# Optimization experiments

Measured on AMD Instinct MI355X. Metric: run time of the kernel, lower is better.

## Reference

```python
"""One inference step of a hybrid diffusion / flow-matching backbone (DEPTH post-norm layers).

Each layer: adaLN-modulated parallel token mixers (bidirectional chunkwise mLSTM + grouped
Fourier token mixing) merged by per-channel sigmoid gates and one output projection, DeepNorm
post-LayerNorm residual; then an adaLN-modulated SwiGLU FFN with DeepNorm post-LayerNorm residual.
Context tokens use c_ctx for modulation and read only context; latent tokens use c, and their
mLSTM scans start from the final context scan state of the same direction.

Inputs:
  x_prompt (BATCH, SEQ, D_MODEL)                      context tokens of new requests (group i)
  x_sample (DEC_BATCH, DEC_SEQ, D_MODEL)              noisy latent grid tokens (group ii), row = t // GRID_W
  c        (DEC_BATCH, D_MODEL)                       conditioning vectors of group ii
  state_C  (DEC_BATCH, DEPTH, 2, N_HEADS, DV, DQK)    cached final context mLSTM matrix memory
  state_n  (DEC_BATCH, DEPTH, 2, N_HEADS, DQK)        cached final context normaliser state
  state_m  (DEC_BATCH, DEPTH, 2, N_HEADS)             cached final context stabiliser state
  weights  (see setup_inputs)
Output tuple (y_prompt, y_sample, new_state_C, new_state_n, new_state_m):
  y_prompt    (BATCH, SEQ, D_MODEL)
  y_sample    (DEC_BATCH, DEC_SEQ, D_MODEL)
  new_state_C (BATCH, DEPTH, 2, N_HEADS, DV, DQK)
  new_state_n (BATCH, DEPTH, 2, N_HEADS, DQK)
  new_state_m (BATCH, DEPTH, 2, N_HEADS)
Direction axis: 0 = forward scan (state after the last context token),
                1 = backward scan (state after the first context token).
"""
import jax, jax.numpy as jnp
from jax import lax

D_MODEL = 1024
BATCH = 16
SEQ = 256
DEPTH = 4
DEC_BATCH = 8
DEC_SEQ = 1024

GRID_W = 64
N_HEADS = 4
DM = 2 * D_MODEL
DV = DM // N_HEADS
DQK = DV // 2
N_FGROUPS = 4
DF = D_MODEL
DG = DF // N_FGROUPS
D_FF = ((8 * D_MODEL // 3 + 255) // 256) * 256
CHUNK = 64
N_GATES = 4 * N_HEADS
ALPHA = (2 * DEPTH) ** 0.25
BETA = (8 * DEPTH) ** -0.25
LN_EPS = 1e-5

Q_END = N_HEADS * DQK
K_END = Q_END + N_HEADS * DQK
V_END = K_END + DM
O_END = V_END + DM
G_END = O_END + N_GATES
F_END = G_END + DF
GA_END = F_END + D_MODEL
N_IN = GA_END + D_MODEL
SPLITS = [Q_END, K_END, V_END, O_END, G_END, F_END, GA_END]


def layer_norm(x, g, b):
    xf = x.astype(jnp.float32)
    mu = xf.mean(-1, keepdims=True)
    var = jnp.square(xf - mu).mean(-1, keepdims=True)
    return ((xf - mu) * lax.rsqrt(var + LN_EPS) * g + b).astype(x.dtype)


def mlstm_chunkwise(q, k, v, ig, lf, C0, n0, m0):
    '''Stabilised mLSTM in chunkwise-parallel form.
    q, k: (B,H,S,DQK); v: (B,H,S,DV); ig (log input gate), lf (log forget gate): (B,H,S)
    C0: (B,H,DV,DQK); n0: (B,H,DQK); m0: (B,H). Returns h (B,H,S,DV) and final (C, n, m).'''
    B, H, S, _ = q.shape
    nc = S // CHUNK

    def to_chunks(t):
        return jnp.moveaxis(t.reshape(B, H, nc, CHUNK, *t.shape[3:]), 2, 0)

    causal = jnp.tril(jnp.ones((CHUNK, CHUNK), bool))

    def step(carry, xs):
        C, n, m = carry
        qc, kc, vc, ic, fc = xs
        b = jnp.cumsum(fc, axis=-1)
        a = b + m[..., None]
        d = jnp.where(causal, b[..., :, None] - b[..., None, :] + ic[..., None, :], -jnp.inf)
        mt = jnp.maximum(a, d.max(-1))
        w = jnp.exp(d - mt[..., None])
        inter = jnp.exp(a - mt)
        s = jnp.einsum('bhtd,bhsd->bhts', qc, kc) * w
        num = jnp.einsum('bhts,bhsv->bhtv', s, vc) + inter[..., None] * jnp.einsum('bhvd,bhtd->bhtv', C, qc)
        den = s.sum(-1) + inter * jnp.einsum('bhd,bhtd->bht', n, qc)
        h = num / jnp.maximum(jnp.abs(den), jnp.exp(-mt))[..., None]
        bl = b[..., -1]
        g = bl[..., None] - b + ic
        ml = jnp.maximum(bl + m, g.max(-1))
        decay = jnp.exp(bl + m - ml)
        wg = jnp.exp(g - ml[..., None])
        C_new = decay[..., None, None] * C + jnp.einsum('bhsv,bhsd->bhvd', vc * wg[..., None], kc)
        n_new = decay[..., None] * n + jnp.einsum('bhs,bhsd->bhd', wg, kc)
        return (C_new, n_new, ml), h

    (C, n, m), hs = lax.scan(step, (C0, n0, m0),
                             (to_chunks(q), to_chunks(k), to_chunks(v), to_chunks(ig), to_chunks(lf)))
    h = jnp.moveaxis(hs, 0, 2).reshape(B, H, S, DV)
    return h, (C, n, m)


def mlstm_bidir(q, k, v, gates, init):
    '''gates: (B,H,S,2,2) [direction, (input, forget)]; init: per-direction (C, n, m).
    Sums the forward and backward scan outputs; returns final states per direction.'''
    hs, finals = [], []
    for d in range(2):
        ig = gates[..., d, 0]
        lf = jax.nn.log_sigmoid(gates[..., d, 1])
        if d == 0:
            h, fin = mlstm_chunkwise(q, k, v, ig, lf, *init[d])
        else:
            h, fin = mlstm_chunkwise(jnp.flip(q, 2), jnp.flip(k, 2), jnp.flip(v, 2),
                                     jnp.flip(ig, 2), jnp.flip(lf, 2), *init[d])
            h = jnp.flip(h, 2)
        hs.append(h)
        finals.append(fin)
    return hs[0] + hs[1], finals


def fourier_seq(u):
    '''Context: real part of the 2-D DFT over (positions, group channels). u: (B,S,DF).'''
    B, S, _ = u.shape
    ug = u.astype(jnp.float32).reshape(B, S, N_FGROUPS, DG)
    return jnp.fft.fftn(ug, axes=(1, 3), norm='ortho').real.reshape(B, S, DF).astype(u.dtype)


def fourier_grid(u):
    '''Latent: real part of the DFT over (grid rows, grid columns, group channels). u: (B,S,DF).'''
    B, S, _ = u.shape
    rows = S // GRID_W
    ug = u.astype(jnp.float32).reshape(B, rows, GRID_W, N_FGROUPS, DG)
    return jnp.fft.fftn(ug, axes=(1, 2, 4), norm='ortho').real.reshape(B, S, DF).astype(u.dtype)


def mixer(h, l, p, init, fourier_fn):
    B, S, _ = h.shape
    proj = h @ p['w_in'][l]
    q, k, v, o, gt, uf, ga, gb = jnp.split(proj, SPLITS, axis=-1)

    def heads(t, dim):
        return t.reshape(B, S, N_HEADS, dim).transpose(0, 2, 1, 3).astype(jnp.float32)

    qh = heads(q, DQK)
    kh = heads(k, DQK) * DQK ** -0.5
    vh = heads(v, DV)
    gates = (gt + p['b_gate'][l]).astype(jnp.float32).reshape(B, S, 2, 2, N_HEADS).transpose(0, 4, 1, 2, 3)
    h_m, finals = mlstm_bidir(qh, kh, vh, gates, init)
    hf = h_m.transpose(0, 2, 1, 3)
    mu = hf.mean(-1, keepdims=True)
    var = jnp.square(hf - mu).mean(-1, keepdims=True)
    hn = (hf - mu) * lax.rsqrt(var + LN_EPS) * p['mh_gain'][l].reshape(N_HEADS, DV)
    og = jax.nn.sigmoid(o.reshape(B, S, N_HEADS, DV).astype(jnp.float32))
    y_a = (hn * og).reshape(B, S, DM).astype(h.dtype) @ p['w_branch_a'][l]
    y_b = fourier_fn(uf) @ p['w_branch_b'][l]
    merged = jax.nn.sigmoid(ga) * y_a + jax.nn.sigmoid(gb) * y_b
    return merged @ p['w_out'][l], finals


def trunk_layer(x, mod, l, p, init, fourier_fn):
    sh1, sc1, g1, sh2, sc2, g2 = jnp.split(mod, 6, axis=-1)
    h = x * (1 + sc1) + sh1
    out, finals = mixer(h, l, p, init, fourier_fn)
    x = layer_norm(ALPHA * x + g1 * out, p['ln_gain'][l, 0], p['ln_bias'][l, 0])
    h2 = x * (1 + sc2) + sh2
    a, u = jnp.split(h2 @ p['w_ffn_in'][l], 2, axis=-1)
    f = (jax.nn.silu(a) * u) @ p['w_ffn_out'][l]
    x = layer_norm(ALPHA * x + g2 * f, p['ln_gain'][l, 1], p['ln_bias'][l, 1])
    return x, finals


def setup_inputs(seed: int = 0) -> dict:
    key = jax.random.key(seed)
    ks = jax.random.split(key, 20)

    def nrm(k, shape, scale):
        return jax.random.normal(k, shape, jnp.float32) * scale

    x_prompt = nrm(ks[0], (BATCH, SEQ, D_MODEL), 1.0)
    x_sample = nrm(ks[1], (DEC_BATCH, DEC_SEQ, D_MODEL), 1.0)
    c = nrm(ks[2], (DEC_BATCH, D_MODEL), 1.0)
    state_C = nrm(ks[3], (DEC_BATCH, DEPTH, 2, N_HEADS, DV, DQK), 0.1)
    state_n = nrm(ks[4], (DEC_BATCH, DEPTH, 2, N_HEADS, DQK), 0.1)
    state_m = jax.random.uniform(ks[5], (DEC_BATCH, DEPTH, 2, N_HEADS), jnp.float32, 0.0, 2.0)
    c_ctx = nrm(ks[6], (D_MODEL,), 1.0)
    w_mod = nrm(ks[7], (DEPTH, D_MODEL, 6 * D_MODEL), D_MODEL ** -0.5)
    b_mod = nrm(ks[8], (DEPTH, 6 * D_MODEL), 0.02)
    w_in = nrm(ks[9], (DEPTH, D_MODEL, N_IN), D_MODEL ** -0.5)
    gate_base = jnp.array([0.0, 3.0], jnp.float32).reshape(1, 1, 2, 1)
    b_gate = (gate_base + nrm(ks[10], (DEPTH, 2, 2, N_HEADS), 0.1)).reshape(DEPTH, N_GATES)
    mh_gain = 1.0 + nrm(ks[11], (DEPTH, DM), 0.02)
    w_branch_a = nrm(ks[12], (DEPTH, DM, D_MODEL), DM ** -0.5)
    w_branch_b = nrm(ks[13], (DEPTH, DF, D_MODEL), DF ** -0.5)
    w_out = nrm(ks[14], (DEPTH, D_MODEL, D_MODEL), BETA * D_MODEL ** -0.5)
    ln_gain = 1.0 + nrm(ks[15], (DEPTH, 2, D_MODEL), 0.02)
    ln_bias = nrm(ks[16], (DEPTH, 2, D_MODEL), 0.02)
    w_ffn_in = nrm(ks[17], (DEPTH, D_MODEL, 2 * D_FF), D_MODEL ** -0.5)
    w_ffn_out = nrm(ks[18], (DEPTH, D_FF, D_MODEL), BETA * D_FF ** -0.5)
    return {'x_prompt': x_prompt, 'x_sample': x_sample, 'c': c,
            'state_C': state_C, 'state_n': state_n, 'state_m': state_m,
            'c_ctx': c_ctx, 'w_mod': w_mod, 'b_mod': b_mod, 'w_in': w_in, 'b_gate': b_gate,
            'mh_gain': mh_gain, 'w_branch_a': w_branch_a, 'w_branch_b': w_branch_b, 'w_out': w_out,
            'ln_gain': ln_gain, 'ln_bias': ln_bias, 'w_ffn_in': w_ffn_in, 'w_ffn_out': w_ffn_out}


def reference(x_prompt, x_sample, c, state_C, state_n, state_m, c_ctx, w_mod, b_mod, w_in, b_gate,
              mh_gain, w_branch_a, w_branch_b, w_out, ln_gain, ln_bias, w_ffn_in, w_ffn_out):
    p = {'w_in': w_in, 'b_gate': b_gate, 'mh_gain': mh_gain, 'w_branch_a': w_branch_a,
         'w_branch_b': w_branch_b, 'w_out': w_out, 'ln_gain': ln_gain, 'ln_bias': ln_bias,
         'w_ffn_in': w_ffn_in, 'w_ffn_out': w_ffn_out}
    f32 = jnp.float32
    bp = x_prompt.shape[0]
    zero_state = (jnp.zeros((bp, N_HEADS, DV, DQK), f32), jnp.zeros((bp, N_HEADS, DQK), f32),
                  jnp.zeros((bp, N_HEADS), f32))
    xp = x_prompt
    xs = x_sample
    new_C, new_n, new_m = [], [], []
    for l in range(DEPTH):
        mod_ctx = (jax.nn.silu(c_ctx) @ w_mod[l] + b_mod[l])[None, None, :]
        xp, fin = trunk_layer(xp, mod_ctx, l, p, (zero_state, zero_state), fourier_seq)
        new_C.append(jnp.stack([fin[0][0], fin[1][0]], axis=1))
        new_n.append(jnp.stack([fin[0][1], fin[1][1]], axis=1))
        new_m.append(jnp.stack([fin[0][2], fin[1][2]], axis=1))
        mod_lat = (jax.nn.silu(c) @ w_mod[l] + b_mod[l])[:, None, :]
        init_lat = tuple((state_C[:, l, d].astype(f32), state_n[:, l, d].astype(f32),
                          state_m[:, l, d].astype(f32)) for d in range(2))
        xs, _ = trunk_layer(xs, mod_lat, l, p, init_lat, fourier_grid)
    new_state_C = jnp.stack(new_C, axis=1)
    new_state_n = jnp.stack(new_n, axis=1)
    new_state_m = jnp.stack(new_m, axis=1)
    return (xp, xs, new_state_C, new_state_n, new_state_m)
```

## Files before the change

kernel.hip:

```cpp
#include <hip/hip_runtime.h>
#include <hip/hip_cooperative_groups.h>
#include <cstdio>
#ifndef ONE_LAUNCH
#define ONE_LAUNCH 1
#endif
namespace cg = cooperative_groups;

typedef unsigned short bf16_t;
using bf16x8 = __attribute__((ext_vector_type(8))) short;
using f32x16 = __attribute__((ext_vector_type(16))) float;
using f32x4 = __attribute__((ext_vector_type(4))) float;
#define DI __device__ __forceinline__
#define MFMA32(a, b, c) __builtin_amdgcn_mfma_f32_32x32x16_bf16((a), (b), (c), 0, 0, 0)
#define MFMA16(a, b, c) __builtin_amdgcn_mfma_f32_16x16x32_bf16((a), (b), (c), 0, 0, 0)

constexpr int NTOK = 12288, NCTX = 4096;
constexpr int NINP = 9344;
constexpr int DFF = 2816;
constexpr float ALPHA = 1.6817928305074290f;
constexpr float LN_EPS = 1e-5f;

constexpr size_t SZ_WIN = (size_t)NINP * 1024 * 2, SZ_WA = 1024ull * 2048 * 2, SZ_WB = 1024ull * 1024 * 2, SZ_WO = SZ_WB,
                 SZ_WF1 = 5632ull * 1024 * 2, SZ_WF2 = 1024ull * 2816 * 2;
constexpr size_t WS_WIN = 0, WS_WA = WS_WIN + SZ_WIN, WS_WB = WS_WA + SZ_WA, WS_WO = WS_WB + SZ_WB, WS_WF1 = WS_WO + SZ_WO,
                 WS_WF2 = WS_WF1 + SZ_WF1, SZ_SLOT = WS_WF2 + SZ_WF2;
constexpr size_t OFF_BC = 2 * SZ_SLOT;
constexpr size_t OFF_A256 = OFF_BC + 512 * 256 * 2;
constexpr size_t OFF_A1024 = OFF_A256 + 256 * 512 * 2;
constexpr size_t OFF_MODP = OFF_A1024 + 1024ull * 2048 * 2;
constexpr size_t OFF_MOD = OFF_MODP + 8ull * 4 * 9 * 6144 * 4;
constexpr size_t OFF_XRES = OFF_MOD + 4ull * 9 * 6144 * 4;
constexpr size_t OFF_HMOD = OFF_XRES + (size_t)NTOK * 1024 * 4;
constexpr size_t OFF_FB = OFF_HMOD;
constexpr size_t OFF_Q = OFF_HMOD + (size_t)NTOK * 1024 * 2;
constexpr size_t OFF_MERGED = OFF_Q;
constexpr size_t OFF_K = OFF_Q + (size_t)NTOK * 1024 * 2;
constexpr size_t OFF_KT = OFF_K + (size_t)NTOK * 1024 * 2;
constexpr size_t OFF_VT = OFF_KT + 16ull * 4 * 256 * 256 * 2;
constexpr size_t OFF_OG = OFF_VT + (size_t)NTOK * 2048 * 2;
constexpr size_t OFF_FF = OFF_OG;
constexpr size_t OFF_UF = OFF_OG + (size_t)NTOK * 2048 * 2;
constexpr size_t OFF_GA = OFF_UF + (size_t)NTOK * 1024 * 2;
constexpr size_t OFF_GB = OFF_GA + (size_t)NTOK * 1024 * 2;
constexpr size_t OFF_GATES = OFF_GB + (size_t)NTOK * 1024 * 2;
constexpr size_t SZ_SC = 2ull * 4 * NTOK * 4;
constexpr size_t OFF_BETA = OFF_GATES + (size_t)NTOK * 16 * 4;
constexpr size_t OFF_MM = OFF_BETA + SZ_SC;
constexpr size_t OFF_EMT = OFF_MM + SZ_SC;
constexpr size_t OFF_WFIN = OFF_EMT + SZ_SC;
constexpr size_t OFF_H0 = OFF_WFIN + SZ_SC;
constexpr size_t OFF_TT = OFF_H0 + (size_t)NTOK * 2048 * 2;
constexpr size_t OFF_PRELN = OFF_TT;
constexpr size_t OFF_HN = OFF_TT + (size_t)NTOK * 2048 * 2;
constexpr size_t OFF_VTC = OFF_HN + (size_t)NTOK * 2048 * 2;
constexpr size_t OFF_C0T = OFF_VTC + 16ull * 2048 * 256 * 2;
constexpr size_t OFF_BAR = OFF_C0T + 64ull * 512 * 256 * 2;
constexpr size_t WS_TOTAL = OFF_BAR + 16384;
constexpr size_t VT_LAT = 16ull * 2048 * 256;
constexpr size_t TT_LAT = 16ull * 4 * 256 * 512;

constexpr size_t OUT_NEWC = (size_t)NTOK * 1024;
constexpr size_t OUT_NEWN = OUT_NEWC + 16ull * 4 * 2 * 4 * 512 * 256;
constexpr size_t OUT_NEWM = OUT_NEWN + 16ull * 4 * 2 * 4 * 256;

constexpr int SMEM_BYTES = 73728;

struct Params {
  const float *x_prompt, *x_sample, *c, *state_C, *state_n, *state_m, *c_ctx, *w_mod, *b_mod, *w_in, *b_gate, *mh_gain,
      *w_a, *w_b, *w_out, *ln_gain, *ln_bias, *w_f1, *w_f2;
  float* out;
  unsigned char* ws;
};

typedef unsigned u32x4 __attribute__((ext_vector_type(4)));
DI u32x4 gld16(const void* p) { u32x4 r; asm volatile("global_load_dwordx4 %0, %1, off" : "=&v"(r) : "v"(p) : "memory"); return r; }
DI unsigned f2bf(float x) { unsigned r; asm("v_cvt_pk_bf16_f32 %0, %1, %1" : "=v"(r) : "v"(x)); return r & 0xffffu; }
DI unsigned pack2(float a, float b) { unsigned r; asm("v_cvt_pk_bf16_f32 %0, %1, %2\n\ts_nop 1" : "=v"(r) : "v"(a), "v"(b)); return r; }
DI float bf2f(unsigned h) { return __uint_as_float(h << 16); }
DI float sigmoidf_(float x) { return 1.f / (1.f + __expf(-x)); }
DI float logsigmoidf_(float x) { return fminf(x, 0.f) - log1pf(__expf(-fabsf(x))); }
DI int mod_index(int tok) { return tok < NCTX ? 0 : 1 + ((tok - NCTX) >> 10); }
DI int tid_() { int t = threadIdx.x; asm volatile("" : "+v"(t)); return t; }
DI int bid_() { int b = blockIdx.x; asm volatile("" : "+s"(b)); return b; }
DI int vblock() { return bid_(); }

DI void tile_decode(int t, int MT, int NT, int& mt, int& nt) {
  const int per_sc = MT * 8;
  const int sc = t / per_sc;
  const int w = t - sc * per_sc;
  int ncols = NT - sc * 8; ncols = ncols > 8 ? 8 : ncols;
  const int per_sr = 8 * ncols;
  const int sr = w / per_sr;
  const int j = w - sr * per_sr;
  mt = sr * 8 + (j & 7);
  nt = sc * 8 + (j >> 3);
}

template <bool KSCALE>
DI void gemm_mainloop(f32x16 (&acc)[2][2], const bf16_t* __restrict__ A, int lda, const bf16_t* __restrict__ B, int ldb, int K,
                      const float* __restrict__ kscale, unsigned char* smem) {
  const int tid = tid_(), lane = tid & 63, wave = tid >> 6;
  const int wm = wave >> 1, wn = wave & 1, r = lane & 31, h = lane >> 5;
  const int lrow = tid >> 3, lkc = tid & 7;
  const bf16_t* ga = A + (size_t)lrow * lda + lkc * 8;
  const bf16_t* gb = B + (size_t)lrow * ldb + lkc * 8;
  u32x4 a0[4], b0[4], a1[4], b1[4];
  const int KT = K >> 6;
#define GL(sa_, sb_, k0)                                                                            \
  {                                                                                                 \
    _Pragma("unroll") for (int i = 0; i < 4; ++i) {                                                 \
      sa_[i] = gld16(ga + (size_t)(32 * i) * lda + (k0));                                           \
      sb_[i] = gld16(gb + (size_t)(32 * i) * ldb + (k0));                                           \
    }                                                                                               \
  }
#define GW8(sa_, sb_) asm volatile("s_waitcnt vmcnt(8)" : "+v"(sa_[0]), "+v"(sa_[1]), "+v"(sa_[2]), "+v"(sa_[3]), "+v"(sb_[0]), "+v"(sb_[1]), "+v"(sb_[2]), "+v"(sb_[3]) : : "memory")
#define GW0(sa_, sb_) asm volatile("s_waitcnt vmcnt(0)" : "+v"(sa_[0]), "+v"(sa_[1]), "+v"(sa_[2]), "+v"(sa_[3]), "+v"(sb_[0]), "+v"(sb_[1]), "+v"(sb_[2]), "+v"(sb_[3]) : : "memory")
#define ST(sa_, sb_, buf, k0)                                                                       \
  {                                                                                                 \
    if (KSCALE) {                                                                                   \
      const float4 s0 = *(const float4*)(kscale + (k0) + lkc * 8);                                  \
      const float4 s1 = *(const float4*)(kscale + (k0) + lkc * 8 + 4);                              \
      _Pragma("unroll") for (int i = 0; i < 4; ++i) {                                               \
        u32x4 v = sb_[i];                                                                           \
        v.x = pack2(bf2f(v.x & 0xffffu) * s0.x, bf2f(v.x >> 16) * s0.y);                            \
        v.y = pack2(bf2f(v.y & 0xffffu) * s0.z, bf2f(v.y >> 16) * s0.w);                            \
        v.z = pack2(bf2f(v.z & 0xffffu) * s1.x, bf2f(v.z >> 16) * s1.y);                            \
        v.w = pack2(bf2f(v.w & 0xffffu) * s1.z, bf2f(v.w >> 16) * s1.w);                            \
        sb_[i] = v;                                                                                 \
      }                                                                                             \
    }                                                                                               \
    unsigned char* sa__ = smem + (buf) * 36864;                                                     \
    unsigned char* sb__ = sa__ + 18432;                                                             \
    _Pragma("unroll") for (int i = 0; i < 4; ++i) {                                                 \
      *(u32x4*)(sa__ + (lrow + 32 * i) * 144 + lkc * 16) = sa_[i];                                  \
      *(u32x4*)(sb__ + (lrow + 32 * i) * 144 + lkc * 16) = sb_[i];                                  \
    }                                                                                               \
  }
#define COMPUTE(buf)                                                                                                          \
  {                                                                                                                           \
    const unsigned char* sa = smem + (buf) * 36864;                                                                           \
    const unsigned char* sb = sa + 18432;                                                                                     \
    _Pragma("unroll") for (int ks = 0; ks < 4; ++ks) {                                                                        \
      bf16x8 af[2], bfr[2];                                                                                                   \
      _Pragma("unroll") for (int mt = 0; mt < 2; ++mt) af[mt] = *(const bf16x8*)(sa + (wm * 64 + mt * 32 + r) * 144 + ks * 32 + h * 16);  \
      _Pragma("unroll") for (int nt = 0; nt < 2; ++nt) bfr[nt] = *(const bf16x8*)(sb + (wn * 64 + nt * 32 + r) * 144 + ks * 32 + h * 16); \
      _Pragma("unroll") for (int mt = 0; mt < 2; ++mt)                                                                        \
        _Pragma("unroll") for (int nt = 0; nt < 2; ++nt) acc[mt][nt] = MFMA32(af[mt], bfr[nt], acc[mt][nt]);                  \
    }                                                                                                                         \
  }
  GL(a0, b0, 0);
  GL(a1, b1, 64);
  GW8(a0, b0);
  ST(a0, b0, 0, 0);
  __syncthreads();
  for (int kt = 0; kt < KT; kt += 2) {
    { const int kn = kt + 2 < KT ? kt + 2 : KT - 1; GL(a0, b0, kn * 64); }
    COMPUTE(0);
    GW8(a1, b1);
    ST(a1, b1, 1, (kt + 1) * 64);
    __syncthreads();
    { const int kn = kt + 3 < KT ? kt + 3 : KT - 1; GL(a1, b1, kn * 64); }
    COMPUTE(1);
    GW8(a0, b0);
    { const int kn = kt + 2 < KT ? kt + 2 : KT - 1; ST(a0, b0, 0, kn * 64); }
    __syncthreads();
  }
  GW0(a1, b1);
#undef GL
#undef GW8
#undef GW0
#undef ST
#undef COMPUTE
}

DI void gemm192_mainloop(f32x16 (&acc)[3][2], const bf16_t* __restrict__ A, int lda, const bf16_t* __restrict__ B, int ldb, int K,
                         unsigned char* smem) {
  const int tid = tid_(), lane = tid & 63, wave = tid >> 6;
  const int wm = wave >> 1, wn = wave & 1, r = lane & 31, h = lane >> 5;
  const int lrow = tid >> 2, lkc = tid & 3;
  const bf16_t* ga = A + (size_t)lrow * lda + lkc * 8;
  const bf16_t* gb = B + (size_t)lrow * ldb + lkc * 8;
  u32x4 a0[3], b0[2], a1[3], b1[2];
  const int KT = K >> 5;
#define GL(sa_, sb_, k0)                                                                            \
  {                                                                                                 \
    _Pragma("unroll") for (int i = 0; i < 3; ++i) sa_[i] = gld16(ga + (size_t)(64 * i) * lda + (k0));  \
    _Pragma("unroll") for (int i = 0; i < 2; ++i) sb_[i] = gld16(gb + (size_t)(64 * i) * ldb + (k0));  \
  }
#define GW5(sa_, sb_) asm volatile("s_waitcnt vmcnt(5)" : "+v"(sa_[0]), "+v"(sa_[1]), "+v"(sa_[2]), "+v"(sb_[0]), "+v"(sb_[1]) : : "memory")
#define GW0(sa_, sb_) asm volatile("s_waitcnt vmcnt(0)" : "+v"(sa_[0]), "+v"(sa_[1]), "+v"(sa_[2]), "+v"(sb_[0]), "+v"(sb_[1]) : : "memory")
#define ST(sa_, sb_, buf)                                                                           \
  {                                                                                                 \
    unsigned char* sa__ = smem + (buf) * 25600;                                                     \
    unsigned char* sb__ = sa__ + 15360;                                                             \
    _Pragma("unroll") for (int i = 0; i < 3; ++i) *(u32x4*)(sa__ + (lrow + 64 * i) * 80 + lkc * 16) = sa_[i];  \
    _Pragma("unroll") for (int i = 0; i < 2; ++i) *(u32x4*)(sb__ + (lrow + 64 * i) * 80 + lkc * 16) = sb_[i];  \
  }
#define COMPUTE(buf)                                                                                                          \
  {                                                                                                                           \
    const unsigned char* sa = smem + (buf) * 25600;                                                                           \
    const unsigned char* sb = sa + 15360;                                                                                     \
    _Pragma("unroll") for (int ks = 0; ks < 2; ++ks) {                                                                        \
      bf16x8 af[3], bfr[2];                                                                                                   \
      _Pragma("unroll") for (int mt = 0; mt < 3; ++mt) af[mt] = *(const bf16x8*)(sa + (wm * 96 + mt * 32 + r) * 80 + ks * 32 + h * 16);   \
      _Pragma("unroll") for (int nt = 0; nt < 2; ++nt) bfr[nt] = *(const bf16x8*)(sb + (wn * 64 + nt * 32 + r) * 80 + ks * 32 + h * 16);  \
      _Pragma("unroll") for (int mt = 0; mt < 3; ++mt)                                                                        \
        _Pragma("unroll") for (int nt = 0; nt < 2; ++nt) acc[mt][nt] = MFMA32(af[mt], bfr[nt], acc[mt][nt]);                  \
    }                                                                                                                         \
  }
  GL(a0, b0, 0);
  GL(a1, b1, 32);
  GW5(a0, b0);
  ST(a0, b0, 0);
  __syncthreads();
  for (int kt = 0; kt < KT; kt += 2) {
    { const int kn = kt + 2 < KT ? kt + 2 : KT - 1; GL(a0, b0, kn * 32); }
    COMPUTE(0);
    GW5(a1, b1);
    ST(a1, b1, 1);
    __syncthreads();
    { const int kn = kt + 3 < KT ? kt + 3 : KT - 1; GL(a1, b1, kn * 32); }
    COMPUTE(1);
    GW5(a0, b0);
    ST(a0, b0, 0);
    __syncthreads();
  }
  GW0(a1, b1);
#undef GL
#undef GW5
#undef GW0
#undef ST
#undef COMPUTE
}
DI void acc_zero3(f32x16 (&acc)[3][2]) {
#pragma unroll
  for (int a = 0; a < 3; ++a)
#pragma unroll
    for (int b = 0; b < 2; ++b)
#pragma unroll
      for (int i = 0; i < 16; ++i) acc[a][b][i] = 0.f;
}
#define RW3(mt, i) (wm_ * 96 + (mt) * 32 + ((i) & 3) + 8 * ((i) >> 2) + 4 * hh_)

DI void acc_zero(f32x16 (&acc)[2][2]) {
#pragma unroll
  for (int a = 0; a < 2; ++a)
#pragma unroll
    for (int b = 0; b < 2; ++b)
#pragma unroll
      for (int i = 0; i < 16; ++i) acc[a][b][i] = 0.f;
}

#define EPI_VARS const int tid_e_ = tid_(), lane_ = tid_e_ & 63, wave_ = tid_e_ >> 6, wm_ = wave_ >> 1, wn_ = wave_ & 1, rr_ = lane_ & 31, hh_ = lane_ >> 5
#define RW(mt, i) (wm_ * 64 + (mt) * 32 + ((i) & 3) + 8 * ((i) >> 2) + 4 * hh_)
#define CL(nt) (wn_ * 64 + (nt) * 32 + rr_)

template <int MODE>
DI void store_tile_bf16(const f32x16 (&acc)[2][2], bf16_t* __restrict__ dst, int ld, unsigned char* smem) {
  EPI_VARS;
#pragma unroll
  for (int mt = 0; mt < 2; ++mt)
#pragma unroll
    for (int nt = 0; nt < 2; ++nt)
#pragma unroll
      for (int i = 0; i < 16; ++i) {
        float v = acc[mt][nt][i];
        if (MODE == 1) v = sigmoidf_(v);
        *(unsigned short*)(smem + RW(mt, i) * 272 + CL(nt) * 2) = (unsigned short)f2bf(v);
      }
  __syncthreads();
#pragma unroll
  for (int i = 0; i < 8; ++i) {
    const int row = (tid_e_ >> 4) + 16 * i, ch = tid_e_ & 15;
    const u32x4 x = *(const u32x4*)(smem + row * 272 + ch * 16);
    *(u32x4*)(dst + (size_t)row * ld + ch * 8) = x;
  }
  __syncthreads();
}

DI void convert_tile(const float* __restrict__ src, int nsrc, int K, bf16_t* __restrict__ dst, int kt, int ntile, int maptype, unsigned char* smem) {
  float* tile = (float*)smem;
  const int tid = tid_(), tx = tid & 63, ty = tid >> 6;
  const int np = ntile * 64 + tx;
  int sc;
  if (maptype == 0) sc = np;
  else if (maptype == 1) sc = np < 6144 ? np : (np < 9216 ? np + 16 : (np < 9232 ? 6144 + (np - 9216) : -1));
  else { const int g = np >> 6, w = np & 63; sc = w < 32 ? g * 32 + w : 2816 + g * 32 + (w - 32); }
  __syncthreads();
#pragma unroll
  for (int i = 0; i < 16; ++i) {
    const int ky = ty + 4 * i;
    tile[ky * 65 + tx] = sc >= 0 ? src[(size_t)(kt * 64 + ky) * nsrc + sc] : 0.f;
  }
  __syncthreads();
#pragma unroll
  for (int i = 0; i < 2; ++i) {
    const int id = tid + 256 * i, nrow = id >> 3, kc = id & 7;
    uint4 v;
    v.x = pack2(tile[(kc * 8 + 0) * 65 + nrow], tile[(kc * 8 + 1) * 65 + nrow]);
    v.y = pack2(tile[(kc * 8 + 2) * 65 + nrow], tile[(kc * 8 + 3) * 65 + nrow]);
    v.z = pack2(tile[(kc * 8 + 4) * 65 + nrow], tile[(kc * 8 + 5) * 65 + nrow]);
    v.w = pack2(tile[(kc * 8 + 6) * 65 + nrow], tile[(kc * 8 + 7) * 65 + nrow]);
    *(uint4*)(dst + (size_t)(ntile * 64 + nrow) * K + kt * 64 + kc * 8) = v;
  }
}

DI void convert_layer(const Params& P, int l, unsigned char* smem) {
  unsigned char* slot = P.ws + (size_t)(l & 1) * SZ_SLOT;
  constexpr int T0 = 146 * 16, T1 = T0 + 16 * 32, T2 = T1 + 16 * 16, T3 = T2 + 16 * 16, T4 = T3 + 88 * 16, T5 = T4 + 16 * 44;
  for (int it = bid_(); it < T5; it += gridDim.x) {
    if (it < T0) convert_tile(P.w_in + (size_t)l * 1024 * 9232, 9232, 1024, (bf16_t*)(slot + WS_WIN), it & 15, it >> 4, 1, smem);
    else if (it < T1) { const int j = it - T0; convert_tile(P.w_a + (size_t)l * 2048 * 1024, 1024, 2048, (bf16_t*)(slot + WS_WA), j & 31, j >> 5, 0, smem); }
    else if (it < T2) { const int j = it - T1; convert_tile(P.w_b + (size_t)l * 1024 * 1024, 1024, 1024, (bf16_t*)(slot + WS_WB), j & 15, j >> 4, 0, smem); }
    else if (it < T3) { const int j = it - T2; convert_tile(P.w_out + (size_t)l * 1024 * 1024, 1024, 1024, (bf16_t*)(slot + WS_WO), j & 15, j >> 4, 0, smem); }
    else if (it < T4) { const int j = it - T3; convert_tile(P.w_f1 + (size_t)l * 1024 * 5632, 5632, 1024, (bf16_t*)(slot + WS_WF1), j & 15, j >> 4, 2, smem); }
    else { const int j = it - T4; convert_tile(P.w_f2 + (size_t)l * 2816 * 1024, 1024, 2816, (bf16_t*)(slot + WS_WF2), j % 44, j / 44, 0, smem); }
  }
}

DI void phase_setup(const Params& P, unsigned char* smem) {
  const int tid = tid_();
  convert_layer(P, 0, smem);
  {
    bf16_t* BC = (bf16_t*)(P.ws + OFF_BC);
    bf16_t* A256 = (bf16_t*)(P.ws + OFF_A256);
    bf16_t* A1024 = (bf16_t*)(P.ws + OFF_A1024);
    const int total = 131072 + 131072 + 2097152;
    for (int e = bid_() * 256 + tid; e < total; e += gridDim.x * 256) {
      if (e < 131072) {
        const int n = e >> 8, k = e & 255, cs = n >> 8, ch = n & 255;
        const float ph = (float)((ch * k) & 255) * (1.f / 128.f);
        BC[e] = (bf16_t)f2bf(cs ? sinpif(ph) : cospif(ph));
      } else if (e < 262144) {
        const int e2 = e - 131072, m = e2 >> 9, k = e2 & 511, cs = k >> 8, p = k & 255;
        const float ph = (float)((m * p) & 255) * (1.f / 128.f);
        A256[e2] = (bf16_t)f2bf(cs ? -sinpif(ph) : cospif(ph));
      } else {
        const int e2 = e - 262144, m = e2 >> 11, k = e2 & 2047, cs = k >> 10, p = k & 1023;
        const int r1 = m >> 6, c1 = m & 63, r2 = p >> 6, c2 = p & 63;
        const float ph = (float)((4 * r1 * r2 + c1 * c2) & 63) * (1.f / 32.f);
        A1024[e2] = (bf16_t)f2bf(cs ? -sinpif(ph) : cospif(ph));
      }
    }
  }
  {
    float4* X = (float4*)(P.ws + OFF_XRES);
    const float4* xp = (const float4*)P.x_prompt;
    const float4* xs = (const float4*)P.x_sample;
    const int n4p = NCTX * 256, n4 = NTOK * 256;
    for (int e = bid_() * 256 + tid; e < n4; e += gridDim.x * 256) X[e] = e < n4p ? xp[e] : xs[e - n4p];
  }
  {
    float* MODP = (float*)(P.ws + OFF_MODP);
    float* red = (float*)smem;
    const int lane = tid & 63, w = tid >> 6;
    for (int it = bid_(); it < 8 * 4 * 24; it += gridDim.x) {
      const int nc = it % 24, l = (it / 24) & 3, ks = it / 96;
      float4 a[9];
#pragma unroll
      for (int j = 0; j < 9; ++j) a[j] = make_float4(0.f, 0.f, 0.f, 0.f);
      const int kb = ks * 128 + w * 32;
      const float* wp = P.w_mod + ((size_t)l * 1024 + kb) * 6144 + nc * 256 + lane * 4;
      for (int k = 0; k < 32; ++k) {
        const float4 wv = *(const float4*)(wp + (size_t)k * 6144);
#pragma unroll
        for (int j = 0; j < 9; ++j) {
          float cv = j == 0 ? P.c_ctx[kb + k] : P.c[(j - 1) * 1024 + kb + k];
          cv = cv * sigmoidf_(cv);
          a[j].x += cv * wv.x; a[j].y += cv * wv.y; a[j].z += cv * wv.z; a[j].w += cv * wv.w;
        }
      }
      __syncthreads();
#pragma unroll
      for (int j = 0; j < 9; ++j) *(float4*)(red + (w * 9 + j) * 256 + lane * 4) = a[j];
      __syncthreads();
      for (int e = tid; e < 9 * 256; e += 256) {
        const int j = e >> 8, n = e & 255;
        const float s = red[(0 * 9 + j) * 256 + n] + red[(1 * 9 + j) * 256 + n] + red[(2 * 9 + j) * 256 + n] + red[(3 * 9 + j) * 256 + n];
        MODP[((size_t)(ks * 4 + l) * 9 + j) * 6144 + nc * 256 + n] = s;
      }
    }
  }
}

DI void phase_modreduce(const Params& P) {
  const float* MODP = (const float*)(P.ws + OFF_MODP);
  float* MOD = (float*)(P.ws + OFF_MOD);
  const int total = 4 * 9 * 6144;
  for (int e = bid_() * 256 + tid_(); e < total; e += gridDim.x * 256) {
    const int n = e % 6144, l = e / (9 * 6144);
    float s = P.b_mod[l * 6144 + n];
#pragma unroll
    for (int ks = 0; ks < 8; ++ks) s += MODP[(size_t)ks * total + e];
    MOD[e] = s;
  }
}

DI void phase_modulate0(const Params& P) {
  const float* MOD = (const float*)(P.ws + OFF_MOD);
  const float4* X = (const float4*)(P.ws + OFF_XRES);
  uint2* H = (uint2*)(P.ws + OFF_HMOD);
  for (int e = bid_() * 256 + tid_(); e < NTOK * 256; e += gridDim.x * 256) {
    const int tok = e >> 8, n = (e & 255) * 4;
    const float* m = MOD + (size_t)mod_index(tok) * 6144;
    const float4 x = X[e];
    const float4 sh = *(const float4*)(m + n), sc = *(const float4*)(m + 1024 + n);
    uint2 o;
    o.x = pack2(x.x * (1.f + sc.x) + sh.x, x.y * (1.f + sc.y) + sh.y);
    o.y = pack2(x.z * (1.f + sc.z) + sh.z, x.w * (1.f + sc.w) + sh.w);
    H[e] = o;
  }
}

DI void phase_gemm_in(const Params& P, int l, unsigned char* smem) {
  const bf16_t* H = (const bf16_t*)(P.ws + OFF_HMOD);
  const bf16_t* W = (const bf16_t*)(P.ws + (size_t)(l & 1) * SZ_SLOT + WS_WIN);
  bf16_t* Q = (bf16_t*)(P.ws + OFF_Q);
  bf16_t* Kn = (bf16_t*)(P.ws + OFF_K);
  bf16_t* KT = (bf16_t*)(P.ws + OFF_KT);
  bf16_t* VT = (bf16_t*)(P.ws + OFF_VT);
  bf16_t* VTC = (bf16_t*)(P.ws + OFF_VTC);
  bf16_t* OG = (bf16_t*)(P.ws + OFF_OG);
  bf16_t* UF = (bf16_t*)(P.ws + OFF_UF);
  bf16_t* GA = (bf16_t*)(P.ws + OFF_GA);
  bf16_t* GB = (bf16_t*)(P.ws + OFF_GB);
  float* GATES = (float*)(P.ws + OFF_GATES);
  for (int t = vblock(); t < 96 * 73; t += gridDim.x) {
    int mtile, ntile;
    tile_decode(t, 96, 73, mtile, ntile);
    const int m0 = mtile * 128, n0 = ntile * 128;
    f32x16 acc[2][2];
    acc_zero(acc);
    gemm_mainloop<false>(acc, H + (size_t)m0 * 1024, 1024, W + (size_t)n0 * 1024, 1024, 1024, nullptr, smem);
    EPI_VARS;
    if (ntile < 8 || (ntile >= 32 && ntile < 72)) {
      bf16_t* dst; int ld, cb; bool sg;
      if (ntile < 8) { dst = Q; ld = 1024; cb = n0; sg = false; }
      else if (ntile < 48) { dst = OG; ld = 2048; cb = n0 - 4096; sg = true; }
      else if (ntile < 56) { dst = UF; ld = 1024; cb = n0 - 6144; sg = false; }
      else if (ntile < 64) { dst = GA; ld = 1024; cb = n0 - 7168; sg = true; }
      else { dst = GB; ld = 1024; cb = n0 - 8192; sg = true; }
      if (sg) store_tile_bf16<1>(acc, dst + (size_t)m0 * ld + cb, ld, smem);
      else store_tile_bf16<0>(acc, dst + (size_t)m0 * ld + cb, ld, smem);
    } else if (ntile < 16) {
      const int cb = n0 - 1024;
#pragma unroll
      for (int mt = 0; mt < 2; ++mt)
#pragma unroll
        for (int nt = 0; nt < 2; ++nt) {
#pragma unroll
          for (int i = 0; i < 16; ++i) { const int tk = m0 + RW(mt, i), kc2 = cb + CL(nt); Kn[((size_t)(tk >> 5) * 4 + (kc2 >> 8)) * 8192 + (tk & 31) * 256 + (kc2 & 255)] = (bf16_t)f2bf(acc[mt][nt][i] * 0.0625f); }
          if (m0 < NCTX) {
            const int kc = cb + CL(nt), hd = kc >> 8, d = kc & 255;
#pragma unroll
            for (int i4 = 0; i4 < 4; ++i4) {
              const int tok0 = m0 + RW(mt, 4 * i4), b = tok0 >> 8, s = tok0 & 255;
              uint2 v;
              v.x = pack2(acc[mt][nt][4 * i4] * 0.0625f, acc[mt][nt][4 * i4 + 1] * 0.0625f);
              v.y = pack2(acc[mt][nt][4 * i4 + 2] * 0.0625f, acc[mt][nt][4 * i4 + 3] * 0.0625f);
              *(uint2*)(KT + ((size_t)((b * 4 + hd) * 256 + d)) * 256 + s) = v;
            }
          }
        }
    } else if (ntile < 32) {
      const int cb = n0 - 2048;
#pragma unroll
      for (int mt = 0; mt < 2; ++mt)
#pragma unroll
        for (int nt = 0; nt < 2; ++nt) {
          const int vc = cb + CL(nt);
#pragma unroll
          for (int i4 = 0; i4 < 4; ++i4) {
            const int tok0 = m0 + RW(mt, 4 * i4);
            uint2 v;
            v.x = pack2(acc[mt][nt][4 * i4], acc[mt][nt][4 * i4 + 1]);
            v.y = pack2(acc[mt][nt][4 * i4 + 2], acc[mt][nt][4 * i4 + 3]);
            *(uint2*)(VT + ((size_t)(tok0 >> 5) * 2048 + vc) * 32 + (tok0 & 31)) = v;
            if (tok0 < NCTX) *(uint2*)(VTC + ((size_t)(tok0 >> 8) * 2048 + vc) * 256 + (tok0 & 255)) = v;
          }
        }
    } else {
      if (wn_ == 0 && rr_ < 16) {
        const int g = rr_;
        const float bg = P.b_gate[l * 16 + g];
        const bool isf = (g >> 2) & 1;
#pragma unroll
        for (int mt = 0; mt < 2; ++mt)
#pragma unroll
          for (int i = 0; i < 16; ++i) {
            float v = acc[mt][0][i] + bg;
            if (isf) v = logsigmoidf_(v);
            GATES[(size_t)(m0 + RW(mt, i)) * 16 + g] = v;
          }
      }
    }
  }
}

DI float wave_excl_sum(float v, int lane) {
  float x = v;
#pragma unroll
  for (int o = 1; o < 64; o <<= 1) { const float y = __shfl_up(x, o, 64); if (lane >= o) x += y; }
  return x - v;
}
DI float wave_excl_max(float v, int lane, float init) {
  float x = v;
#pragma unroll
  for (int o = 1; o < 64; o <<= 1) { const float y = __shfl_up(x, o, 64); if (lane >= o) x = fmaxf(x, y); }
  const float p = __shfl_up(x, 1, 64);
  return lane == 0 ? init : fmaxf(init, p);
}

template <int E>
DI void scan_wave(const Params& P, int l, int sid) {
  const int lane = tid_() & 63;
  const int dir = sid & 1, hd = (sid >> 1) & 3, seq = sid >> 3;
  const bool lat = seq >= 16;
  const int S = E * 64;
  const int tok0 = lat ? NCTX + (seq - 16) * 1024 : seq * 256;
  const float* G = (const float*)(P.ws + OFF_GATES);
  const size_t gi = (size_t)(dir * 4 + hd) * NTOK;
  float* BETA = (float*)(P.ws + OFF_BETA) + gi;
  float* MM = (float*)(P.ws + OFF_MM) + gi;
  float* EMT = (float*)(P.ws + OFF_EMT) + gi;
  float* WFIN = (float*)(P.ws + OFF_WFIN) + gi;
  const int gi_i = dir * 8 + hd, gi_f = dir * 8 + 4 + hd;
  const float m0 = lat ? P.state_m[(((seq - 16) * 4 + l) * 2 + dir) * 4 + hd] : 0.f;
  float tot = 0.f;
#pragma unroll
  for (int e = 0; e < E; ++e) {
    const int j = lane * E + e, tok = dir == 0 ? tok0 + j : tok0 + S - 1 - j;
    tot += G[(size_t)tok * 16 + gi_f];
// ... 778 lines not shown
```

Before: 6.881 ms.

## Use 64-wide K tiles with single LDS buffer in 192-row GEMM mainloop

The 192x128 GEMM mainloop now loads K-tiles of 64 instead of 32, with twice as many registers in flight per thread. It drops LDS double buffering for a single buffer, so each iteration adds an extra barrier before the shared-memory store. The aim is to halve the number of loop iterations and barriers per K, and to keep more global-load bytes in flight. In exchange it costs more VGPRs and serialises LDS writes behind compute, which may reduce overlap or occupancy.

```diff
diff --git a/kernel.hip b/kernel.hip
--- a/kernel.hip
+++ b/kernel.hip
@@ -177,57 +177,59 @@
                          unsigned char* smem) {
   const int tid = tid_(), lane = tid & 63, wave = tid >> 6;
   const int wm = wave >> 1, wn = wave & 1, r = lane & 31, h = lane >> 5;
-  const int lrow = tid >> 2, lkc = tid & 3;
+  const int lrow = tid >> 3, lkc = tid & 7;
   const bf16_t* ga = A + (size_t)lrow * lda + lkc * 8;
   const bf16_t* gb = B + (size_t)lrow * ldb + lkc * 8;
-  u32x4 a0[3], b0[2], a1[3], b1[2];
-  const int KT = K >> 5;
+  u32x4 a0[6], b0[4], a1[6], b1[4];
+  const int KT = K >> 6;
 #define GL(sa_, sb_, k0)                                                                            \
   {                                                                                                 \
-    _Pragma("unroll") for (int i = 0; i < 3; ++i) sa_[i] = gld16(ga + (size_t)(64 * i) * lda + (k0));  \
-    _Pragma("unroll") for (int i = 0; i < 2; ++i) sb_[i] = gld16(gb + (size_t)(64 * i) * ldb + (k0));  \
-  }
-#define GW5(sa_, sb_) asm volatile("s_waitcnt vmcnt(5)" : "+v"(sa_[0]), "+v"(sa_[1]), "+v"(sa_[2]), "+v"(sb_[0]), "+v"(sb_[1]) : : "memory")
-#define GW0(sa_, sb_) asm volatile("s_waitcnt vmcnt(0)" : "+v"(sa_[0]), "+v"(sa_[1]), "+v"(sa_[2]), "+v"(sb_[0]), "+v"(sb_[1]) : : "memory")
-#define ST(sa_, sb_, buf)                                                                           \
+    _Pragma("unroll") for (int i = 0; i < 6; ++i) sa_[i] = gld16(ga + (size_t)(32 * i) * lda + (k0));  \
+    _Pragma("unroll") for (int i = 0; i < 4; ++i) sb_[i] = gld16(gb + (size_t)(32 * i) * ldb + (k0));  \
+  }
+#define GW10(sa_, sb_) asm volatile("s_waitcnt vmcnt(10)" : "+v"(sa_[0]), "+v"(sa_[1]), "+v"(sa_[2]), "+v"(sa_[3]), "+v"(sa_[4]), "+v"(sa_[5]), "+v"(sb_[0]), "+v"(sb_[1]), "+v"(sb_[2]), "+v"(sb_[3]) : : "memory")
+#define GW0(sa_, sb_) asm volatile("s_waitcnt vmcnt(0)" : "+v"(sa_[0]), "+v"(sa_[1]), "+v"(sa_[2]), "+v"(sa_[3]), "+v"(sa_[4]), "+v"(sa_[5]), "+v"(sb_[0]), "+v"(sb_[1]), "+v"(sb_[2]), "+v"(sb_[3]) : : "memory")
+#define ST(sa_, sb_)                                                                                \
   {                                                                                                 \
-    unsigned char* sa__ = smem + (buf) * 25600;                                                     \
-    unsigned char* sb__ = sa__ + 15360;                                                             \
-    _Pragma("unroll") for (int i = 0; i < 3; ++i) *(u32x4*)(sa__ + (lrow + 64 * i) * 80 + lkc * 16) = sa_[i];  \
-    _Pragma("unroll") for (int i = 0; i < 2; ++i) *(u32x4*)(sb__ + (lrow + 64 * i) * 80 + lkc * 16) = sb_[i];  \
-  }
-#define COMPUTE(buf)                                                                                                          \
+    unsigned char* sa__ = smem;                                                                     \
+    unsigned char* sb__ = smem + 27648;                                                             \
+    _Pragma("unroll") for (int i = 0; i < 6; ++i) *(u32x4*)(sa__ + (lrow + 32 * i) * 144 + lkc * 16) = sa_[i];  \
+    _Pragma("unroll") for (int i = 0; i < 4; ++i) *(u32x4*)(sb__ + (lrow + 32 * i) * 144 + lkc * 16) = sb_[i];  \
+  }
+#define COMPUTE()                                                                                                             \
   {                                                                                                                           \
-    const unsigned char* sa = smem + (buf) * 25600;                                                                           \
-    const unsigned char* sb = sa + 15360;                                                                                     \
-    _Pragma("unroll") for (int ks = 0; ks < 2; ++ks) {                                                                        \
+    const unsigned char* sa = smem;                                                                                           \
+    const unsigned char* sb = smem + 27648;                                                                                   \
+    _Pragma("unroll") for (int ks = 0; ks < 4; ++ks) {                                                                        \
       bf16x8 af[3], bfr[2];                                                                                                   \
-      _Pragma("unroll") for (int mt = 0; mt < 3; ++mt) af[mt] = *(const bf16x8*)(sa + (wm * 96 + mt * 32 + r) * 80 + ks * 32 + h * 16);   \
-      _Pragma("unroll") for (int nt = 0; nt < 2; ++nt) bfr[nt] = *(const bf16x8*)(sb + (wn * 64 + nt * 32 + r) * 80 + ks * 32 + h * 16);  \
+      _Pragma("unroll") for (int mt = 0; mt < 3; ++mt) af[mt] = *(const bf16x8*)(sa + (wm * 96 + mt * 32 + r) * 144 + ks * 32 + h * 16);  \
+      _Pragma("unroll") for (int nt = 0; nt < 2; ++nt) bfr[nt] = *(const bf16x8*)(sb + (wn * 64 + nt * 32 + r) * 144 + ks * 32 + h * 16); \
       _Pragma("unroll") for (int mt = 0; mt < 3; ++mt)                                                                        \
         _Pragma("unroll") for (int nt = 0; nt < 2; ++nt) acc[mt][nt] = MFMA32(af[mt], bfr[nt], acc[mt][nt]);                  \
     }                                                                                                                         \
   }
   GL(a0, b0, 0);
-  GL(a1, b1, 32);
-  GW5(a0, b0);
-  ST(a0, b0, 0);
+  GL(a1, b1, 64);
+  GW10(a0, b0);
+  ST(a0, b0);
   __syncthreads();
   for (int kt = 0; kt < KT; kt += 2) {
-    { const int kn = kt + 2 < KT ? kt + 2 : KT - 1; GL(a0, b0, kn * 32); }
-    COMPUTE(0);
-    GW5(a1, b1);
-    ST(a1, b1, 1);
+    { const int kn = kt + 2 < KT ? kt + 2 : KT - 1; GL(a0, b0, kn * 64); }
+    COMPUTE();
+    GW10(a1, b1);
     __syncthreads();
-    { const int kn = kt + 3 < KT ? kt + 3 : KT - 1; GL(a1, b1, kn * 32); }
-    COMPUTE(1);
-    GW5(a0, b0);
-    ST(a0, b0, 0);
+    ST(a1, b1);
+    __syncthreads();
+    { const int kn = kt + 3 < KT ? kt + 3 : KT - 1; GL(a1, b1, kn * 64); }
+    COMPUTE();
+    GW10(a0, b0);
+    __syncthreads();
+    ST(a0, b0);
     __syncthreads();
   }
   GW0(a1, b1);
 #undef GL
-#undef GW5
+#undef GW10
 #undef GW0
 #undef ST
 #undef COMPUTE
```

New measurement: 6.812 ms. No clear change (-1.0%).
